# Kernel optimization log

Measured on AMD Instinct MI355X. Metric: run time of the kernel, lower is better.

Reference implementation:

```python
import math
import jax, jax.numpy as jnp
from jax import lax
import numpy as np

D_MODEL = 1024
BATCH = 8
SEQ = 4096
DEPTH = 4

N_MIXERS = 3
REL_BUCKETS = 32
REL_EXACT = REL_BUCKETS // 2
REL_MAX_DIST = 128
ATTN_HEADS = 16
HEAD_DIM = D_MODEL // ATTN_HEADS
NSA_KV_HEADS = 4
NSA_QPG = ATTN_HEADS // NSA_KV_HEADS
CMP_STRIDE = 16
CMP_LEN = 2 * CMP_STRIDE
CMP_HIDDEN = 2 * HEAD_DIM
SEL_BLOCK = 64
SEL_COUNT = 16
NSA_WINDOW = 512
NSA_QBLOCK = 64
NSA_IN = ATTN_HEADS * HEAD_DIM + 6 * NSA_KV_HEADS * HEAD_DIM + 3 * ATTN_HEADS
HGRN_HEADS = 8
HGRN_KDIM = D_MODEL // HGRN_HEADS
HGRN_VDIM = D_MODEL // HGRN_HEADS
HGRN_CHUNK = 64
SWA_KV_HEADS = 2
SWA_QPG = ATTN_HEADS // SWA_KV_HEADS
SWA_WINDOW = 128
SWA_BLOCK = SWA_WINDOW
SWA_IN = ATTN_HEADS * HEAD_DIM + 2 * SWA_KV_HEADS * HEAD_DIM
D_FF = 2816
LN_EPS = 1e-5
RMS_EPS = 1e-6
NEG_INF = -1e30
N_NSA = len(range(0, DEPTH, N_MIXERS))
N_HGRN = len(range(1, DEPTH, N_MIXERS))
N_SWA = len(range(2, DEPTH, N_MIXERS))


F32 = jnp.float32


def _layer_norm(x, g, b):
    xf = x.astype(F32)
    mu = jnp.mean(xf, axis=-1, keepdims=True)
    xc = xf - mu
    var = jnp.mean(xc * xc, axis=-1, keepdims=True)
    return (xc * lax.rsqrt(var + LN_EPS) * g.astype(F32) + b.astype(F32)).astype(x.dtype)


def _swiglu(x, w_gate, w_up, w_down):
    return (jax.nn.silu(x @ w_gate) * (x @ w_up)) @ w_down


def _t5_bucket(dist):
    n = jnp.maximum(dist, 0)
    nf = jnp.maximum(n, 1).astype(F32)
    large = REL_EXACT + (jnp.log(nf / REL_EXACT) / math.log(REL_MAX_DIST / REL_EXACT)
                         * (REL_BUCKETS - REL_EXACT)).astype(jnp.int32)
    return jnp.where(n < REL_EXACT, n, jnp.minimum(large, REL_BUCKETS - 1))


def _rel_bias(table, dist):
    return jnp.moveaxis(table[_t5_bucket(dist)], -1, 0).astype(F32)


def _masked_softmax(logits, valid):
    p = jax.nn.softmax(jnp.where(valid, logits.astype(F32), NEG_INF), axis=-1)
    return jnp.where(valid, p, 0.0)


def _lower_bounds(lb_param):
    sm = jax.nn.softmax(lb_param.astype(F32), axis=0)
    return jnp.cumsum(sm, axis=0) - sm[0]


def _nsa(x, w_in, w_out, cmp_pos, cmp_w1, cmp_w2, rel_bias):
    B, T, _ = x.shape
    dt = x.dtype
    G, Q, Dh = NSA_KV_HEADS, NSA_QPG, HEAD_DIM
    n_cmp = T // CMP_STRIDE - 1
    n_blk = T // SEL_BLOCK
    n_sel = min(SEL_COUNT, n_blk)
    n_qb = T // NSA_QBLOCK
    scale = Dh ** -0.5
    kvw = G * Dh
    h = x @ w_in
    sizes = [ATTN_HEADS * Dh] + [kvw] * 6
    q, k_c, v_c, k_s, v_s, k_w, v_w, gate = jnp.split(h, np.cumsum(sizes).tolist(), axis=-1)

    def heads(z):
        return z.reshape(B, T, G, Dh)

    def compress(z, pos, w1, w2):
        ch = heads(z).reshape(B, T // CMP_STRIDE, CMP_STRIDE, G, Dh)
        blk = jnp.concatenate([ch[:, :-1], ch[:, 1:]], axis=2) + pos[:, None, :]
        hid = jax.nn.gelu(jnp.einsum('bnlgd,lde->bnge', blk, w1))
        return jnp.einsum('bnge,ed->bgnd', hid, w2)

    kc = compress(k_c, cmp_pos[0], cmp_w1[0], cmp_w2[0])
    vc = compress(v_c, cmp_pos[1], cmp_w1[1], cmp_w2[1])
    cmp_end = CMP_STRIDE * jnp.arange(n_cmp, dtype=jnp.int32) + CMP_LEN - 1
    ci = np.arange(n_cmp)[:, None]
    bj = np.arange(n_blk)[None, :]
    overlap = jnp.asarray(((CMP_STRIDE * ci < SEL_BLOCK * (bj + 1)) &
                           (CMP_STRIDE * ci + CMP_LEN > SEL_BLOCK * bj)).astype(np.float32))

    def sel_blocks(z):
        return heads(z).reshape(B, n_blk, SEL_BLOCK, G, Dh).transpose(0, 3, 1, 2, 4)

    ks, vs = sel_blocks(k_s), sel_blocks(v_s)

    def win_keys(z):
        return jnp.pad(heads(z).transpose(0, 2, 1, 3), ((0, 0), (0, 0), (NSA_WINDOW, 0), (0, 0)))

    kw, vw = win_keys(k_w), win_keys(v_w)
    q_blocks = q.reshape(B, n_qb, NSA_QBLOCK, G, Q, Dh).transpose(1, 0, 3, 4, 2, 5)
    g_blocks = jax.nn.sigmoid(gate.astype(F32)).reshape(B, n_qb, NSA_QBLOCK, G, Q, 3).transpose(1, 0, 3, 4, 2, 5)
    bi = jnp.arange(B)[:, None, None, None]
    gi = jnp.arange(G)[None, :, None, None]
    tab_g = rel_bias.reshape(REL_BUCKETS, G, Q).transpose(1, 0, 2)
    blk_ids = jnp.arange(n_blk, dtype=jnp.int32)
    tok_in_blk = jnp.arange(SEL_BLOCK, dtype=jnp.int32)
    win_off = jnp.arange(NSA_WINDOW + NSA_QBLOCK, dtype=jnp.int32)

    def block(args):
        qb, gb, qi = args
        t = qi * NSA_QBLOCK + jnp.arange(NSA_QBLOCK, dtype=jnp.int32)
        d_c = t[:, None] - cmp_end[None, :]
        l_c = (jnp.einsum('bgqtd,bgnd->bgqtn', qb, kc).astype(F32) * scale
               + _rel_bias(rel_bias, d_c).reshape(G, Q, NSA_QBLOCK, n_cmp))
        p_c = _masked_softmax(l_c, d_c >= 0)
        o_c = jnp.einsum('bgqtn,bgnd->bgqtd', p_c.astype(dt), vc)
        imp = jnp.einsum('bgqtn,nj->bgtj', p_c, overlap)
        cur = (t // SEL_BLOCK)[:, None]
        forced = (blk_ids == 0) | (blk_ids == cur) | (blk_ids == cur - 1)
        imp = jnp.where(blk_ids > cur, -1e9, jnp.where(forced, 1e9, imp))
        _, idx = lax.top_k(imp, n_sel)
        k_g = ks[bi, gi, idx].reshape(B, G, NSA_QBLOCK, n_sel * SEL_BLOCK, Dh)
        v_g = vs[bi, gi, idx].reshape(B, G, NSA_QBLOCK, n_sel * SEL_BLOCK, Dh)
        pos = (idx[..., None] * SEL_BLOCK + tok_in_blk).reshape(B, G, NSA_QBLOCK, n_sel * SEL_BLOCK)
        d_s = t[:, None] - pos
        b_s = tab_g[gi, _t5_bucket(d_s)].transpose(0, 1, 4, 2, 3).astype(F32)
        l_s = jnp.einsum('bgqtd,bgtsd->bgqts', qb, k_g).astype(F32) * scale + b_s
        p_s = _masked_softmax(l_s, (d_s >= 0)[:, :, None])
        o_s = jnp.einsum('bgqts,bgtsd->bgqtd', p_s.astype(dt), v_g)
        start = qi * NSA_QBLOCK
        k_wb = lax.dynamic_slice_in_dim(kw, start, NSA_WINDOW + NSA_QBLOCK, axis=2)
        v_wb = lax.dynamic_slice_in_dim(vw, start, NSA_WINDOW + NSA_QBLOCK, axis=2)
        s_abs = start - NSA_WINDOW + win_off
        d_w = t[:, None] - s_abs[None, :]
        valid_w = (d_w >= 0) & (d_w < NSA_WINDOW) & (s_abs >= 0)[None, :]
        l_w = (jnp.einsum('bgqtd,bgsd->bgqts', qb, k_wb).astype(F32) * scale
               + _rel_bias(rel_bias, d_w).reshape(G, Q, NSA_QBLOCK, NSA_WINDOW + NSA_QBLOCK))
        p_w = _masked_softmax(l_w, valid_w)
        o_w = jnp.einsum('bgqts,bgsd->bgqtd', p_w.astype(dt), v_wb)
        return (gb[..., 0:1] * o_c + gb[..., 1:2] * o_s + gb[..., 2:3] * o_w).astype(dt)

    o = lax.map(block, (q_blocks, g_blocks, jnp.arange(n_qb, dtype=jnp.int32)))
    o = o.transpose(1, 0, 4, 2, 3, 5).reshape(B, T, D_MODEL)
    return o @ w_out


def _hgrn2(x, w_in, w_out, norm_gain, lb):
    B, T, _ = x.shape
    H, K, V, C = HGRN_HEADS, HGRN_KDIM, HGRN_VDIM, HGRN_CHUNK
    n_ch = T // C
    h = (x @ w_in).astype(F32)
    zq, zf, zi, zg = jnp.split(h, 4, axis=-1)
    lbf = lb.astype(F32)
    q = jax.nn.silu(zq)
    log_f = jnp.logaddexp(jnp.log(lbf), jnp.log1p(-lbf) + jax.nn.log_sigmoid(zf))
    k = (1.0 - lbf) * jax.nn.sigmoid(-zf)

    def chunks(z, d):
        return z.reshape(B, n_ch, C, H, d).transpose(1, 0, 3, 2, 4)

    causal = jnp.tril(jnp.ones((C, C), dtype=bool))[None, None, :, :, None]

    def step(S, inp):
        qc, kc, vc, gc = inp
        bcum = jnp.cumsum(gc, axis=2)
        o_inter = jnp.einsum('bhck,bhkv->bhcv', qc * jnp.exp(bcum), S)
        diff = jnp.where(causal, bcum[:, :, :, None, :] - bcum[:, :, None, :, :], -jnp.inf)
        a = jnp.einsum('bhtk,bhsk,bhtsk->bhts', qc, kc, jnp.exp(diff))
        o_intra = jnp.einsum('bhts,bhsv->bhtv', a, vc)
        b_last = bcum[:, :, -1]
        S_new = (jnp.exp(b_last)[..., None] * S
                 + jnp.einsum('bhsk,bhsv->bhkv', kc * jnp.exp(b_last[:, :, None] - bcum), vc))
        return S_new, o_inter + o_intra

    S0 = jnp.zeros((B, H, K, V), F32)
    _, o = lax.scan(step, S0, (chunks(q, K), chunks(k, K), chunks(zi, V), chunks(log_f, K)))
    o = o.transpose(1, 0, 3, 2, 4).reshape(B, T, H, V)
    o = o * lax.rsqrt(jnp.mean(o * o, axis=-1, keepdims=True) + RMS_EPS) * norm_gain.astype(F32)
    o = o * jax.nn.silu(zg.reshape(B, T, H, V))
    return o.reshape(B, T, D_MODEL).astype(x.dtype) @ w_out


def _swa(x, w_in, w_out, sinks, rel_bias):
    B, T, _ = x.shape
    nb = T // SWA_BLOCK
    Kv, Q, Dh, L = SWA_KV_HEADS, SWA_QPG, HEAD_DIM, SWA_BLOCK
    scale = Dh ** -0.5
    h = x @ w_in
    q, k, v = jnp.split(h, [ATTN_HEADS * Dh, ATTN_HEADS * Dh + Kv * Dh], axis=-1)
    q = q.reshape(B, nb, L, Kv, Q, Dh)

    def band(z):
        z = jnp.pad(z.reshape(B, T, Kv, Dh), ((0, 0), (L, 0), (0, 0), (0, 0))).reshape(B, nb + 1, L, Kv, Dh)
        return jnp.concatenate([z[:, :-1], z[:, 1:]], axis=2)

    kb, vb = band(k), band(v)
    tl = jnp.arange(L, dtype=jnp.int32)
    sl = jnp.arange(2 * L, dtype=jnp.int32)
    dist = tl[:, None] + L - sl[None, :]
    bias = _rel_bias(rel_bias, dist).reshape(Kv, Q, L, 2 * L)
    abs_s = jnp.arange(nb, dtype=jnp.int32)[:, None] * L - L + sl[None, :]
    valid = ((dist >= 0) & (dist < SWA_WINDOW))[None] & (abs_s >= 0)[:, None, :]
    logits = jnp.einsum('bntgqd,bnsgd->bngqts', q, kb).astype(F32) * scale + bias
    logits = jnp.where(valid[None, :, None, None], logits, NEG_INF)
    sink = sinks.astype(F32).reshape(Kv, Q)[None, None, :, :, None, None]
    m = jnp.maximum(jnp.max(logits, axis=-1, keepdims=True), sink)
    e = jnp.exp(logits - m)
    p = e / (jnp.sum(e, axis=-1, keepdims=True) + jnp.exp(sink - m))
    o = jnp.einsum('bngqts,bnsgd->bntgqd', p.astype(x.dtype), vb).reshape(B, T, D_MODEL)
    return o @ w_out


def setup_inputs(seed: int = 0) -> dict:
    key = jax.random.key(seed)
    ks = jax.random.split(key, 22)
    beta = (8.0 * DEPTH) ** -0.25
    D = D_MODEL

    def nrm(k, shape, scale):
        return jax.random.normal(k, shape, F32) * scale

# ... rest of the reference not shown
```

## Files before the change

kernel.hip:

```cpp
#include <hip/hip_runtime.h>
#include <hip/hip_cooperative_groups.h>
#include <cstdio>
namespace cg = cooperative_groups;

typedef unsigned short bf16_t;
typedef short bf16x8 __attribute__((ext_vector_type(8)));
typedef short s16x4 __attribute__((ext_vector_type(4)));
typedef float f32x4 __attribute__((ext_vector_type(4)));
typedef float f32x16 __attribute__((ext_vector_type(16)));
typedef unsigned u32x2 __attribute__((ext_vector_type(2)));
typedef unsigned u32x4 __attribute__((ext_vector_type(4)));
#define LAS __attribute__((address_space(3)))
#define DI __device__ __forceinline__

constexpr int MTOK = 32768, DM = 1024, DFF = 2816, SEQ = 4096, NB = 8;
constexpr float ALPHA = 1.681792830507429f;
constexpr size_t MiB = 1ull << 20;
constexpr size_t W_GU1 = 0, W_D1 = 11534336, W_GU2 = 17301504, W_D2 = 28835840, W_IN = 34603008, W_OUT = 42991616,
                 W_W1T = 45088768, W_W2T = 46137344, W_C = 46170112;
constexpr size_t C_GU1 = W_C, C_GU2 = C_GU1 + 2 * 5632 * 4, C_IN = C_GU2 + 2 * 5632 * 4, C_POSB = C_IN + 2 * 4096 * 4,
                 C_LBV = C_POSB + 2 * 256 * 4, C_BTAB = C_LBV + 1024 * 4, C_END = C_BTAB + 16 * 132 * 4;
constexpr size_t WS_TB = 48 * MiB, WS_BIG = 112 * MiB, WS_O = 432 * MiB, WS_MISC = 496 * MiB;
constexpr size_t WS_DSTATS = WS_MISC, WS_STATS = WS_DSTATS + 262144, WS_SUMSQ = WS_STATS + 3 * MiB, WS_KC = WS_SUMSQ + 1 * MiB, WS_VC = WS_KC + 1 * MiB, WS_BAR = WS_VC + 1 * MiB,
                 WS_G13 = WS_BAR + 16384, WS_B13 = WS_G13 + 13 * 4096, WS_END = WS_B13 + 13 * 4096;
static_assert(C_END <= 48 * MiB, "weights region");
constexpr int LDS_BYTES = 144 * 1024;

struct P {
  const float *x, *rel_bias, *ln_gain, *ln_bias, *f1g, *f1u, *f1d, *f2g, *f2u, *f2d, *nsa_win, *nsa_wout, *nsa_pos, *nsa_w1, *nsa_w2,
      *hg_win, *hg_wout, *hg_gain, *hg_lb, *swa_win, *swa_wout, *swa_sinks;
  float* out; unsigned char* ws;
  int rep_nsa, rep_conv, rep_cmp, rep_misc, rep_down, rep_hg, rep_epi, rep_pad;
};

DI unsigned pk2(float a, float b) { typedef __bf16 bf2 __attribute__((ext_vector_type(2))); bf2 v; v[0] = (__bf16)a; v[1] = (__bf16)b; return __builtin_bit_cast(unsigned, v); }
DI bf16_t f2bf(float a) { return __builtin_bit_cast(unsigned short, (__bf16)a); }
DI float bf2f(bf16_t v) { return __uint_as_float(((unsigned)v) << 16); }
DI int lane_id_() { int l; asm volatile("v_mbcnt_lo_u32_b32 %0, -1, 0\n\tv_mbcnt_hi_u32_b32 %0, -1, %0" : "=v"(l)); return l; }
DI void lds_barrier() { asm volatile("s_waitcnt lgkmcnt(0)\n\ts_barrier" ::: "memory"); }
DI float sigmoidf_(float v) { return __builtin_amdgcn_rcpf(1.0f + __builtin_amdgcn_exp2f(-1.4426950408889634f * v)); }


#define XB_TMO      128
#define XB_XCNT(j)  (256  + 64 * (j))
#define XB_XSUB(j)  (1280 + 64 * (j))
#define XB_XGEN(j)  (2304 + 64 * (j))
#define XB_TOP      3328
#define XB_TOPGEN   3392
#define XCD_BAR_WORDS 3456
#define XB_SPIN_CAP (1u << 20)
// ... 71 lines not shown
  int tid_ = wv * 64 + lane_id_(); asm volatile("" : "+v"(tid_)); const int tid = tid_, wid = __builtin_amdgcn_readfirstlane(tid >> 6), lane = tid & 63, wr = wid >> 2, wc = wid & 3, fr = lane & 15, fq = lane >> 4;
  const int K = g.K, nt = K / BK;
  unsigned voffA[2];
#pragma unroll
  for (int i = 0; i < 2; ++i) { int R, C; stage_rc(tid * 16 + i * 8192, R, C); voffA[i] = (unsigned)(R * K + C) * 2u; }
  const size_t kstep = (size_t)(BK * 2), hstep = (size_t)HALF * K * 2, tstep = 2 * hstep;
  const unsigned ldsw = (unsigned)wid * 1024u;
  const int aoff = lds_byte(wr * 64 + fr, fq * 8), boff = lds_byte(wc * 32 + fr, fq * 8);
#define PG8_SA(b, h) (((b) * 2 + (h)) * HTB)
#define PG8_SB(b, h) ((4 + (b) * 2 + (h)) * HTB)
#define PG8_STAGE(bufoff, gbase, voff) do { _Pragma("unroll") for (int _i = 0; _i < 2; ++_i) \
    __builtin_amdgcn_global_load_lds((const unsigned*)((const char*)(gbase) + (voff)[_i]), (LAS unsigned*)(lds + (bufoff) + ldsw + _i * 8192), 16, 0, 0); } while (0)
#define PG8_LDA(dst, b, h) do { _Pragma("unroll") for (int m = 0; m < 4; ++m) _Pragma("unroll") for (int k = 0; k < 2; ++k) dst[m][k] = *(const LAS bf16x8*)(lds + PG8_SA(b, h) + aoff + m * 2048 + k * 1024); } while (0)
#define PG8_LDB(dst, b, h) do { _Pragma("unroll") for (int n = 0; n < 2; ++n) _Pragma("unroll") for (int k = 0; k < 2; ++k) dst[n][k] = *(const LAS bf16x8*)(lds + PG8_SB(b, h) + boff + n * 2048 + k * 1024); } while (0)
#define PG8_MMA(ai, bj, At, Bt) do { __builtin_amdgcn_s_setprio(1); _Pragma("unroll") for (int m = 0; m < 4; ++m) _Pragma("unroll") for (int n = 0; n < 2; ++n) _Pragma("unroll") for (int k = 0; k < 2; ++k) \
    acc[ai][bj][m][n] = __builtin_amdgcn_mfma_f32_16x16x32_bf16(Bt[n][k], At[m][k], acc[ai][bj][m][n], 0, 0, 0); __builtin_amdgcn_s_setprio(0); } while (0)
#define PG8_WAIT_V(n) asm volatile("s_waitcnt vmcnt(" #n ")" ::: "memory")
#define PG8_WAIT_L(n) asm volatile("s_waitcnt lgkmcnt(" #n ")" ::: "memory")
#define PG8_BAR __builtin_amdgcn_s_barrier()
#define PG8_SCHED __builtin_amdgcn_sched_barrier(0)
  Unit cur, nxt; int ui = 0;
  if (!S.next(0, cur)) return;
  f32x4 acc[2][2][4][2];
#pragma unroll
  for (int a = 0; a < 2; ++a)
#pragma unroll
    for (int b = 0; b < 2; ++b)
#pragma unroll
      for (int m = 0; m < 4; ++m)
#pragma unroll
        for (int n = 0; n < 2; ++n) acc[a][b][m][n] = (f32x4){0.f, 0.f, 0.f, 0.f};
// ... 59 lines not shown
    float ra[8], rb[8];
#pragma unroll
    for (int i = 0; i < 8; ++i) { float mu, rstd; row_affine(stats, u.pm * 256 + (i >> 2) * 128 + wr * 64 + (i & 3) * 16 + fr, ra[i], rb[i], mu, rstd); }
#pragma unroll
    for (int ai = 0; ai < 2; ++ai)
#pragma unroll
      for (int m = 0; m < 4; ++m) {
        const int row = u.pm * 256 + ai * 128 + wr * 64 + m * 16 + fr; const float a = ra[ai * 4 + m], bb = rb[ai * 4 + m];
        u32x4 w;
#pragma unroll
        for (int n = 0; n < 2; ++n) {
          const f32x4 gv = acc[ai][0][m][n] * a + c1g[n] * bb + c2g[n], uv = acc[ai][1][m][n] * a + c1u[n] * bb + c2u[n];
          float h[4];
#pragma unroll
          for (int j = 0; j < 4; ++j) h[j] = gv[j] * sigmoidf_(gv[j]) * uv[j];
          w[2 * n] = pk2(h[0], h[1]); w[2 * n + 1] = pk2(h[2], h[3]);
        }
        *(u32x4*)(H + (size_t)row * DFF + hcol) = w;
        asm volatile("" ::: "memory");
      }
  }
};
struct EpiRes {
  float* T; const float* Tin; const float* stats_prev; const float* g; const float* b; float* stats_new; bf16_t* tb; float scale; int reps;
  DI void operator()(const f32x4 (&acc)[2][2][4][2], const pg8::Unit& u, int wr, int wc, int fr, int fq) const {
    const int col0 = u.pn * 256 + wc * 32 + 8 * fq;
    float rmu[8], rrs[8];
#pragma unroll
    for (int i = 0; i < 8; ++i) { float a, bb; row_affine(stats_prev, u.pm * 256 + (i >> 2) * 128 + wr * 64 + (i & 3) * 16 + fr, a, bb, rmu[i], rrs[i]); }
#pragma unroll
    for (int ai = 0; ai < 2; ++ai)
#pragma unroll
      for (int mp = 0; mp < 2; ++mp) {
        f32x4 tpv[2][2][2];
#pragma unroll
        for (int mm = 0; mm < 2; ++mm)
#pragma unroll
          for (int bj = 0; bj < 2; ++bj)
#pragma unroll
            for (int n = 0; n < 2; ++n) tpv[mm][bj][n] = *(const f32x4*)(Tin + (size_t)(u.pm * 256 + ai * 128 + wr * 64 + (2 * mp + mm) * 16 + fr) * DM + col0 + bj * 128 + 4 * n);
#pragma unroll
        for (int mm = 0; mm < 2; ++mm) {
          const int m = 2 * mp + mm, row = u.pm * 256 + ai * 128 + wr * 64 + m * 16 + fr; const float mu = rmu[ai * 4 + m], rstd = rrs[ai * 4 + m];
          float rs = 0.f, rq = 0.f;
#pragma unroll
          for (int bj = 0; bj < 2; ++bj) {
            u32x4 w;
#pragma unroll
            for (int n = 0; n < 2; ++n) {
              const size_t off = (size_t)row * DM + col0 + bj * 128 + 4 * n;
              f32x4 tp = tpv[mm][bj][n];
              tp = (tp - mu) * rstd * (*(const f32x4*)(g + col0 + bj * 128 + 4 * n)) + *(const f32x4*)(b + col0 + bj * 128 + 4 * n);
              const f32x4 tn = tp * ALPHA + acc[ai][bj][m][n] * scale;
              *(f32x4*)(T + off) = tn;
              w[2 * n] = pk2(tn[0], tn[1]); w[2 * n + 1] = pk2(tn[2], tn[3]);
              rs += tn[0] + tn[1] + tn[2] + tn[3]; rq += tn[0] * tn[0] + tn[1] * tn[1] + tn[2] * tn[2] + tn[3] * tn[3];
            }
            *(u32x4*)(tb + (size_t)row * DM + col0 + bj * 128) = w;
          }
          rs += __shfl_xor(rs, 16); rs += __shfl_xor(rs, 32); rq += __shfl_xor(rq, 16); rq += __shfl_xor(rq, 32);
          if (fq == 0) { atomicAdd(stats_new + 2 * row, rs); atomicAdd(stats_new + 2 * row + 1, rq); }
        }
        asm volatile("" ::: "memory");
      }
  }
};
struct EpiIn {
  int mode; bf16_t* h; int ld; const float* stats; const float* c1; const float* c2; const float* lbv;
  bf16_t *hq, *hk, *hv, *hg; _Float16* hlf; int reps;
  template <int SECT>
  DI void body(const f32x4 (&acc)[2][2][4][2], const pg8::Unit& u, int wr, int wc, int fr, int fq) const {
    const int col0 = u.pn * 256 + wc * 32 + 8 * fq;
#pragma unroll
    for (int ai = 0; ai < 2; ++ai)
#pragma unroll
      for (int m = 0; m < 4; ++m) {
        const int row = u.pm * 256 + ai * 128 + wr * 64 + m * 16 + fr; float a, bb, mu, rstd; row_affine(stats, row, a, bb, mu, rstd);
#pragma unroll
        for (int bj = 0; bj < 2; ++bj) {
// ... 33 lines not shown
DI void conv_strip(int wv, LAS unsigned char* lds, const float* src, int ldn, int K, int n0, int nvalid, bf16_t* dst, int dstrow0, const float* g, const float* b, float* c1, float* c2, bool perm = true, int kbeg = 0, int kend = -1) {
  if (kend < 0) kend = K;
  LAS bf16_t* tile = (LAS bf16_t*)lds;
  LAS float* red = (LAS float*)(lds + 64 * 72 * 2);
  int tid_ = wv * 64 + lane_id_(); asm volatile("" : "+v"(tid_)); const int tid = tid_, kr = tid >> 4, nc = (tid & 15) * 4;
  const bool colok = (n0 + nc) < nvalid;
  float s1[4] = {0.f, 0.f, 0.f, 0.f}, s2[4] = {0.f, 0.f, 0.f, 0.f};
  f32x4 w[2];
#pragma unroll
  for (int rr = 0; rr < 2; ++rr) w[rr] = colok ? *(const f32x4*)(src + (size_t)(kbeg + kr + rr * 32) * ldn + n0 + nc) : (f32x4){0.f, 0.f, 0.f, 0.f};
  for (int k0 = kbeg; k0 < kend; k0 += 64) {
    lds_barrier();
#pragma unroll
    for (int rr = 0; rr < 2; ++rr) { const int k = k0 + kr + rr * 32; const float gk = g ? g[k] : 1.0f, bk = b ? b[k] : 0.0f;
#pragma unroll
      for (int j = 0; j < 4; ++j) { const bf16_t v = f2bf(w[rr][j] * gk); tile[(nc + j) * 72 + kr + rr * 32] = v; s1[j] += bf2f(v); s2[j] += bk * w[rr][j]; } }
    if (k0 + 64 < kend) {
#pragma unroll
      for (int rr = 0; rr < 2; ++rr) w[rr] = colok ? *(const f32x4*)(src + (size_t)(k0 + 64 + kr + rr * 32) * ldn + n0 + nc) : (f32x4){0.f, 0.f, 0.f, 0.f};
    }
    lds_barrier();
    { const int n = tid >> 3, kc = (tid & 7) * 8; const int cc = n & 31, slot = (n & 32) + (perm ? 16 * ((cc >> 2) & 1) + 4 * (cc >> 3) + (cc & 3) : cc);
      *(u32x4*)(dst + (size_t)(dstrow0 + slot) * K + k0 + kc) = *(const LAS u32x4*)(tile + n * 72 + kc); }
  }
  if (c1) {
    __syncthreads();
#pragma unroll
    for (int j = 0; j < 4; ++j) { red[kr * 64 + nc + j] = s1[j]; red[2048 + kr * 64 + nc + j] = s2[j]; }
    __syncthreads();
    if (tid < 128) { const int n = tid & 63, which = tid >> 6; float s = 0.f; for (int i = 0; i < 32; ++i) s += red[which * 2048 + i * 64 + n]; (which ? c2 : c1)[dstrow0 + n] = s; }
  }
// ... 34 lines not shown
    } else {
      const int s = j - 272 - nin - 16;
      if (s < 4) { const int kv = s >> 1, st = s & 1; float* pb = (float*)(ws + C_POSB) + kv * 256;
        conv_strip(wv, lds, p.nsa_w1 + ((size_t)slot * 2 + kv) * 2048 * 128, 128, 2048, st * 64, 128, (bf16_t*)(ws + W_W1T) + (size_t)kv * 128 * 2048, st * 64, nullptr, p.nsa_pos + ((size_t)slot * 2 + kv) * 2048, pb + 128, pb, false); }
      else { const int kv = s - 4; conv_strip(wv, lds, p.nsa_w2 + ((size_t)slot * 2 + kv) * 128 * 64, 64, 128, 0, 64, (bf16_t*)(ws + W_W2T) + (size_t)kv * 64 * 128, 0, nullptr, nullptr, nullptr, nullptr, false); }
    }
  }
}

DI void init_phase(int wv, const P& p_) {
  P p = p_; { size_t z_ = 0; asm volatile("" : "+s"(z_)); p.ws = p_.ws + z_; }
  int tid_ = wv * 64 + lane_id_(); asm volatile("" : "+v"(tid_)); const size_t gtid = (size_t)blockIdx.x * 512 + tid_, gsz = (size_t)gridDim.x * 512;
  for (size_t i = gtid; i < (4 * MiB) / 16; i += gsz) ((f32x4*)(p.ws + WS_STATS))[i] = (f32x4){0.f, 0.f, 0.f, 0.f};
  for (size_t i = gtid; i < (size_t)MTOK; i += gsz) { ((float*)(p.ws + WS_DSTATS))[2 * i] = 0.f; ((float*)(p.ws + WS_DSTATS))[2 * i + 1] = 1024.0f * (1.0f - 1e-5f); }
  if (gtid < 13 * 1024) { ((float*)(p.ws + WS_G13))[gtid] = gtid < 1024 ? 1.0f : p.ln_gain[gtid - 1024]; ((float*)(p.ws + WS_B13))[gtid] = gtid < 1024 ? 0.0f : p.ln_bias[gtid - 1024]; }
  for (size_t i = gtid; i < (size_t)MTOK * DM / 4; i += gsz) { const f32x4 v = ((const f32x4*)p.x)[i]; u32x2 w; w.x = pk2(v[0], v[1]); w.y = pk2(v[2], v[3]); ((u32x2*)(p.ws + WS_TB))[i] = w; }
  if (gtid < 16 * 132) { const int hd = (int)gtid / 132, d = (int)gtid % 132; int bk;
    if (d < 16) bk = d; else { const float v = logf((float)d / 16.0f) / 2.0794415416798357f * 16.0f; bk = 16 + (int)v; if (bk > 31 || d >= 128) bk = 31; }
    ((float*)(p.ws + C_BTAB))[gtid] = p.rel_bias[bk * 16 + hd]; }
  if (gtid < 1024) { const float a0 = p.hg_lb[gtid], a1 = p.hg_lb[1024 + gtid], a2 = p.hg_lb[2048 + gtid], a3 = p.hg_lb[3072 + gtid];
    const float mx = fmaxf(fmaxf(a0, a1), fmaxf(a2, a3)); const float e0 = expf(a0 - mx), e1 = expf(a1 - mx), e2 = expf(a2 - mx), e3 = expf(a3 - mx);
    ((float*)(p.ws + C_LBV))[gtid] = e1 / (e0 + e1 + e2 + e3); }
}

DI void final_ln(int wv, const P& p_, const float* stats, const float* g, const float* b) {
  P p = p_; { size_t z_ = 0; asm volatile("" : "+s"(z_)); p.ws = p_.ws + z_; }
  int tid_ = wv * 64 + lane_id_(); asm volatile("" : "+v"(tid_)); const size_t gtid = (size_t)blockIdx.x * 512 + tid_, gsz = (size_t)gridDim.x * 512;
  for (size_t i = gtid; i < (size_t)MTOK * DM / 4; i += gsz) {
    const int row = (int)(i >> 8), c = (int)(i & 255) * 4; float a, bb, mu, rstd; row_affine(stats, row, a, bb, mu, rstd);
    const f32x4 v = ((const f32x4*)p.out)[i]; ((f32x4*)p.out)[i] = (v - mu) * rstd * (*(const f32x4*)(g + c)) + *(const f32x4*)(b + c);
  }
}
#define MFMA32(a, b, c) __builtin_amdgcn_mfma_f32_32x32x16_bf16((a), (b), (c), 0, 0, 0)
#define MFMA16(a, b, c) __builtin_amdgcn_mfma_f32_16x16x32_bf16((a), (b), (c), 0, 0, 0)
DI int crow(int reg, int h) { return (reg & 3) + 8 * (reg >> 2) + 4 * h; }
constexpr int KS_STRIDE = 72;

struct KVRegs { u32x4 k; bf16x8 v; };
DI void kv_load(KVRegs& r, const bf16_t* kg, const bf16_t* vg, size_t ldg, int tid) {
  asm volatile("" : "+v"(tid));
  const int key = tid >> 3, d8 = (tid & 7) * 8;
  r.k = *(const u32x4*)(kg + (size_t)key * ldg + d8); r.v = *(const bf16x8*)(vg + (size_t)key * ldg + d8);
}
DI void kv_store(const KVRegs& r, LAS bf16_t* Ks, LAS bf16_t* Vt, int vstride, int vcol0, int tid) {
  asm volatile("" : "+v"(tid));
// ... 316 lines not shown
        __syncthreads();
        if (j < qi) { const size_t go = (size_t)(b * SEQ + (j + 1) * 64) * ld + g * 64; kv_load(kvr, hb + go + 2048, hb + go + 2304, ld, tid); }
        attn_tile(KsB[buf], VtB[buf], 68, qf, O, m, l, t, tw, 8, r, h, j * 64, 1, 512, true, btl);
        buf ^= 1;
      }
      const float lt = l + __shfl_xor(l, 32); const float sc = lt > 0.f ? gw / lt : 0.f;
#pragma unroll
      for (int dt = 0; dt < 2; ++dt)
#pragma unroll
        for (int reg = 0; reg < 16; ++reg) O[dt][reg] = OUTL[(dt * 16 + reg) * 512 + tid] + sc * O[dt][reg];
    }
    bf16_t* op = ob + (size_t)(b * SEQ + t) * DM + head * 64;
#pragma unroll
    for (int dt = 0; dt < 2; ++dt)
#pragma unroll
      for (int i4 = 0; i4 < 4; ++i4) { u32x2 w; w.x = pk2(O[dt][4 * i4], O[dt][4 * i4 + 1]); w.y = pk2(O[dt][4 * i4 + 2], O[dt][4 * i4 + 3]); *(u32x2*)(op + dt * 32 + 8 * i4 + 4 * h) = w; }
  }
}

DI void swa_attn_phase(int wv, const P& p_, int slot, LAS unsigned char* lds) {
  P p = p_; { size_t z_ = 0; asm volatile("" : "+s"(z_)); p.ws = p_.ws + z_; }
  const bf16_t* hb = (const bf16_t*)(p.ws + WS_BIG); const int ld = 1280;
  bf16_t* ob = (bf16_t*)(p.ws + WS_O);
  LAS bf16_t* KsB[2] = {(LAS bf16_t*)lds, (LAS bf16_t*)(lds + 17920)}; LAS bf16_t* VtB[2] = {(LAS bf16_t*)(lds + 9216), (LAS bf16_t*)(lds + 17920 + 9216)};
  LAS float* BT = (LAS float*)(lds + 35840);
  int tid_ = wv * 64 + lane_id_(); asm volatile("" : "+v"(tid_)); const int tid = tid_, wid = tid >> 6, lane = tid & 63, r = lane & 31, h = lane >> 5, tl = r >> 3, hd = r & 7;
  int buf = 0;
  for (int it = blockIdx.x; it < 2048; it += gridDim.x) {
    const int b = it >> 8, kv = (it >> 7) & 1, t0 = (it & 127) * 32;
    const int tw = t0 + 4 * wid, t = tw + tl, head = kv * 8 + hd;
    const int lo = t0 - 127, first = lo <= 0 ? 0 : (lo >> 6), last = (t0 + 31) >> 6;
// ... 8 lines not shown
    float m = p.swa_sinks[slot * 16 + head] * 1.4426950408889634f, l = (h == 0) ? 1.0f : 0.0f;
    f32x16 O[2]; zero_o(O);
#pragma unroll 1
    for (int j = first; j <= last; ++j) {
      kv_store(kvr, KsB[buf], VtB[buf], 68, 0, tid);
      __syncthreads();
      if (j < last) { const size_t go = (size_t)(b * SEQ + (j + 1) * 64) * ld + kv * 64; kv_load(kvr, hb + go + 1024, hb + go + 1152, ld, tid); }
      attn_tile(KsB[buf], VtB[buf], 68, qf, O, m, l, t, tw, 4, r, h, j * 64, 1, 128, true, btl);
      buf ^= 1;
    }
    const float lt = l + __shfl_xor(l, 32); const float sc = 1.0f / lt;
    bf16_t* op = ob + (size_t)(b * SEQ + t) * DM + head * 64;
#pragma unroll
    for (int dt = 0; dt < 2; ++dt)
#pragma unroll
      for (int i4 = 0; i4 < 4; ++i4) { u32x2 w; w.x = pk2(sc * O[dt][4 * i4], sc * O[dt][4 * i4 + 1]); w.y = pk2(sc * O[dt][4 * i4 + 2], sc * O[dt][4 * i4 + 3]); *(u32x2*)(op + dt * 32 + 8 * i4 + 4 * h) = w; }
  }
}
constexpr size_t HG_Q = WS_BIG, HG_K = WS_BIG + 64 * MiB, HG_V = WS_BIG + 128 * MiB, HG_G = WS_BIG + 192 * MiB, HG_LF = WS_BIG + 256 * MiB;
DI void hgrn_scan_phase(int wv, const P& p_, LAS unsigned char* lds, float* sumsq) {
  P p = p_; { size_t z_ = 0; asm volatile("" : "+s"(z_)); p.ws = p_.ws + z_; }
  const bf16_t* hq = (const bf16_t*)(p.ws + HG_Q); const bf16_t* hk = (const bf16_t*)(p.ws + HG_K); const bf16_t* hv = (const bf16_t*)(p.ws + HG_V);
  const _Float16* hlf = (const _Float16*)(p.ws + HG_LF);
  bf16_t* oraw = (bf16_t*)(p.ws + WS_TB);
  LAS bf16_t* Q = (LAS bf16_t*)lds; LAS bf16_t* Kr = (LAS bf16_t*)(lds + 17408); LAS float* BC = (LAS float*)(lds + 34816); LAS bf16_t* KDT = (LAS bf16_t*)(lds + 68608);
  LAS bf16_t* VT = (LAS bf16_t*)(lds + 87040); LAS bf16_t* ST = (LAS bf16_t*)(lds + 91648); LAS bf16_t* AB = (LAS bf16_t*)(lds + 100352);
  LAS float* SEG = (LAS float*)(lds + 109568); LAS float* DEC = (LAS float*)(lds + 111616); LAS _Float16* LF = (LAS _Float16*)(lds + 112128);
  int tid_ = wv * 64 + lane_id_(); asm volatile("" : "+v"(tid_)); const int tid = tid_, wid = tid >> 6, lane = tid & 63, fr = lane & 15, fq = lane >> 4;
  for (int it = blockIdx.x; it < 256; it += gridDim.x) {
    const int b = it >> 5, hh = (it >> 2) & 7, vq = it & 3;
    __syncthreads();
    for (int i = tid; i < 32 * 136 / 2; i += 512) ((LAS unsigned*)ST)[i] = 0u;
    f32x4 sreg[2]; sreg[0] = (f32x4){0.f, 0.f, 0.f, 0.f}; sreg[1] = sreg[0];
    u32x4 pq[2], pkk[2], plf[2], pv;
    const size_t gb = (size_t)(b * SEQ) * 1024 + hh * 128;
    auto prefetch = [&](int c) {
#pragma unroll
      for (int i = 0; i < 2; ++i) { const int idx = tid + 512 * i, row = idx >> 4, c8 = (idx & 15) * 8; const size_t off = gb + (size_t)(c * 64 + row) * 1024 + c8;
        pq[i] = *(const u32x4*)(hq + off); pkk[i] = *(const u32x4*)(hk + off); plf[i] = *(const u32x4*)(hlf + off); }
// ... 88 lines not shown
        sreg[0] *= dc; sreg[1] *= dc;
#pragma unroll
        for (int k2 = 0; k2 < 2; ++k2) {
          const bf16x8 af = *(const LAS bf16x8*)(KDT + (16 * wid + fr) * 72 + 32 * k2 + 8 * fq);
#pragma unroll
          for (int v2 = 0; v2 < 2; ++v2) { const bf16x8 vb = *(const LAS bf16x8*)(VT + (16 * v2 + fr) * 72 + 32 * k2 + 8 * fq); sreg[v2] = MFMA16(af, vb, sreg[v2]); }
        }
#pragma unroll
        for (int v2 = 0; v2 < 2; ++v2) { u32x2 w; w.x = pk2(sreg[v2][0], sreg[v2][1]); w.y = pk2(sreg[v2][2], sreg[v2][3]); *(LAS u32x2*)(ST + (16 * v2 + fr) * 136 + 16 * wid + 4 * fq) = w; }
      }
    }
  }
}
DI void hgrn_norm_phase(int wv, const P& p_, int slot) {
  P p = p_; { size_t z_ = 0; asm volatile("" : "+s"(z_)); p.ws = p_.ws + z_; }
  const bf16_t* oraw = (const bf16_t*)(p.ws + WS_TB); const bf16_t* hg = (const bf16_t*)(p.ws + HG_G); const float* sumsq = (const float*)(p.ws + WS_SUMSQ);
  bf16_t* ob = (bf16_t*)(p.ws + WS_O); const float* gain = p.hg_gain + slot * 128;
  int tid_ = wv * 64 + lane_id_(); asm volatile("" : "+v"(tid_)); const size_t gtid = (size_t)blockIdx.x * 512 + tid_, gsz = (size_t)gridDim.x * 512;
  for (size_t i = gtid; i < (size_t)MTOK * 1024 / 8; i += gsz) {
    const size_t e = i * 8; const int row = (int)(e >> 10), col = (int)(e & 1023), hh = col >> 7, vv = col & 127;
    const float rs = rsqrtf(sumsq[(size_t)row * 8 + hh] * (1.0f / 128.0f) + 1e-6f);
    const bf16x8 o8 = *(const bf16x8*)(oraw + e), g8 = *(const bf16x8*)(hg + e);
    u32x4 w;
#pragma unroll
    for (int j = 0; j < 4; ++j) w[j] = pk2(bf2f((bf16_t)o8[2 * j]) * rs * gain[vv + 2 * j] * bf2f((bf16_t)g8[2 * j]), bf2f((bf16_t)o8[2 * j + 1]) * rs * gain[vv + 2 * j + 1] * bf2f((bf16_t)g8[2 * j + 1]));
    *(u32x4*)(ob + e) = w;
  }
}
#define REP_NSA 1
#define REP_CONV 1
#define REP_CMP 1
#define REP_MISC 1
#define REP_DOWN 1
#define REP_HG 1
#define REP_EPI 1
#ifndef SKIP_MIXERS
#define SKIP_MIXERS 0
#endif
__global__ void __launch_bounds__(512, 2) mega_fwd(P p) {
  extern __shared__ __attribute__((aligned(16))) unsigned char lds_raw[];
// ... 37 lines not shown
          for (int rep = 0; rep < p.rep_cmp; ++rep) nsa_compress_phase(wv, p, lds);
          GSYNC();
          for (int rep = 0; rep < p.rep_nsa; ++rep) { if (rep) GSYNC(); nsa_attn_phase(wv, p, lds); }
        }
        else if (kind == 1) {
          for (int rep = p.rep_hg - 1; rep >= 0; --rep) hgrn_scan_phase(wv, p, lds, (float*)(ws + (rep ? WS_KC : WS_SUMSQ)));
          GSYNC(); hgrn_norm_phase(wv, p, slot); }
        else {
          for (int rep = 0; rep < p.rep_misc; ++rep) swa_attn_phase(wv, p, slot, lds);
        }
#endif
        GSYNC();
        gr.A = ob; gr.Bt = (const bf16_t*)(ws + W_OUT); gr.M = MTOK; gr.N = DM; gr.K = DM; scale = 1.0f;
      }
      pg8::StaticOrder S2; S2.init(gr.M, gr.N, gridDim.x, blockIdx.x);
      EpiRes R; R.reps = 1; R.T = p.out; R.Tin = lnp >= 0 ? p.out : p.x; R.stats_prev = stp; R.g = (const float*)(ws + WS_G13) + (size_t)(lnp + 1) * DM; R.b = (const float*)(ws + WS_B13) + (size_t)(lnp + 1) * DM;
      R.stats_new = stats + (size_t)(lnp + 1) * MTOK * 2; R.tb = tb; R.scale = scale;
      for (int rep = (s != 1 ? p.rep_down : 1) - 1; rep >= 0; --rep) {
        if (rep) { R.T = (float*)(ws + WS_BIG + 192 * MiB); R.tb = (bf16_t*)(ws + WS_O); R.stats_new = (float*)(ws + WS_KC); }
        else { R.T = p.out; R.tb = tb; R.stats_new = stats + (size_t)(lnp + 1) * MTOK * 2; }
        pg8::gemm_phase(wv, lds, gr, S2, R);
        GSYNC();
      }
    }
  }
  final_ln(wv, p, (float*)(ws + WS_STATS) + (size_t)11 * MTOK * 2, p.ln_gain + 11 * DM, p.ln_bias + 11 * DM);
}

extern "C" void kernel_launch(void* const* d_in, const int* in_sizes, int n_in, void* d_out, int out_size, void* d_ws, size_t ws_size, hipStream_t stream) {
  static int grid = 0;
  if (grid == 0) {
    if (n_in != 22 || ws_size < WS_END) { fprintf(stderr, "kernel_launch: unexpected n_in %d / ws_size %zu (need %zu)\n", n_in, ws_size, (size_t)WS_END); grid = -1; return; }
    int dev = 0, cus = 0, per_cu = 0;
    hipGetDevice(&dev); hipDeviceGetAttribute(&cus, hipDeviceAttributeMultiprocessorCount, dev);
    if (hipFuncSetAttribute((const void*)mega_fwd, hipFuncAttributeMaxDynamicSharedMemorySize, LDS_BYTES) != hipSuccess) { fprintf(stderr, "hipFuncSetAttribute failed\n"); grid = -1; return; }
// ... 17 lines not shown
```

Baseline: 9.180 ms.

## Keep residual stream only in fp16 and switch GEMMs to f16 MFMA

The fp32 residual buffer is removed. The residual now lives only in the half-precision token buffer, which each residual GEMM epilogue reads and rewrites in place, and the final LayerNorm reads it from there. To keep the extra mantissa bits, the shared GEMM moves from bf16 to f16 MFMA, and all its operands (converted weights, SwiGLU hidden, attention outputs, HGRN-normed output, input cast) are packed as fp16. This removes a large fp32 read and write per residual update. The HGRN raw-output scratch moves into the output buffer. The risk is reduced dynamic range (fp16 overflow in the residual or FFN hidden) and precision loss from storing the residual in 16 bits.

```diff
diff --git a/kernel.hip b/kernel.hip
--- a/kernel.hip
+++ b/kernel.hip
@@ -6,6 +6,7 @@
 typedef unsigned short bf16_t;
 typedef short bf16x8 __attribute__((ext_vector_type(8)));
 typedef short s16x4 __attribute__((ext_vector_type(4)));
+typedef _Float16 half8 __attribute__((ext_vector_type(8)));
 typedef float f32x4 __attribute__((ext_vector_type(4)));
 typedef float f32x16 __attribute__((ext_vector_type(16)));
 typedef unsigned u32x2 __attribute__((ext_vector_type(2)));
@@ -34,6 +35,9 @@
 };
 
 DI unsigned pk2(float a, float b) { typedef __bf16 bf2 __attribute__((ext_vector_type(2))); bf2 v; v[0] = (__bf16)a; v[1] = (__bf16)b; return __builtin_bit_cast(unsigned, v); }
+DI unsigned pkh2(float a, float b) { typedef _Float16 h2 __attribute__((ext_vector_type(2))); h2 v; v[0] = (_Float16)a; v[1] = (_Float16)b; return __builtin_bit_cast(unsigned, v); }
+DI bf16_t f2h(float a) { return __builtin_bit_cast(unsigned short, (_Float16)a); }
+DI float h2f(bf16_t v) { return (float)__builtin_bit_cast(_Float16, v); }
 DI bf16_t f2bf(float a) { return __builtin_bit_cast(unsigned short, (__bf16)a); }
 DI float bf2f(bf16_t v) { return __uint_as_float(((unsigned)v) << 16); }
 DI int lane_id_() { int l; asm volatile("v_mbcnt_lo_u32_b32 %0, -1, 0\n\tv_mbcnt_hi_u32_b32 %0, -1, %0" : "=v"(l)); return l; }
@@ -135,7 +139,7 @@
 #define PG8_LDA(dst, b, h) do { _Pragma("unroll") for (int m = 0; m < 4; ++m) _Pragma("unroll") for (int k = 0; k < 2; ++k) dst[m][k] = *(const LAS bf16x8*)(lds + PG8_SA(b, h) + aoff + m * 2048 + k * 1024); } while (0)
 #define PG8_LDB(dst, b, h) do { _Pragma("unroll") for (int n = 0; n < 2; ++n) _Pragma("unroll") for (int k = 0; k < 2; ++k) dst[n][k] = *(const LAS bf16x8*)(lds + PG8_SB(b, h) + boff + n * 2048 + k * 1024); } while (0)
 #define PG8_MMA(ai, bj, At, Bt) do { __builtin_amdgcn_s_setprio(1); _Pragma("unroll") for (int m = 0; m < 4; ++m) _Pragma("unroll") for (int n = 0; n < 2; ++n) _Pragma("unroll") for (int k = 0; k < 2; ++k) \
-    acc[ai][bj][m][n] = __builtin_amdgcn_mfma_f32_16x16x32_bf16(Bt[n][k], At[m][k], acc[ai][bj][m][n], 0, 0, 0); __builtin_amdgcn_s_setprio(0); } while (0)
+    acc[ai][bj][m][n] = __builtin_amdgcn_mfma_f32_16x16x32_f16(__builtin_bit_cast(half8, Bt[n][k]), __builtin_bit_cast(half8, At[m][k]), acc[ai][bj][m][n], 0, 0, 0); __builtin_amdgcn_s_setprio(0); } while (0)
 #define PG8_WAIT_V(n) asm volatile("s_waitcnt vmcnt(" #n ")" ::: "memory")
 #define PG8_WAIT_L(n) asm volatile("s_waitcnt lgkmcnt(" #n ")" ::: "memory")
 #define PG8_BAR __builtin_amdgcn_s_barrier()
@@ -225,7 +229,7 @@
           float h[4];
 #pragma unroll
           for (int j = 0; j < 4; ++j) h[j] = gv[j] * sigmoidf_(gv[j]) * uv[j];
-          w[2 * n] = pk2(h[0], h[1]); w[2 * n + 1] = pk2(h[2], h[3]);
+          w[2 * n] = pkh2(h[0], h[1]); w[2 * n + 1] = pkh2(h[2], h[3]);
         }
         *(u32x4*)(H + (size_t)row * DFF + hcol) = w;
         asm volatile("" ::: "memory");
@@ -233,47 +237,43 @@
   }
 };
 struct EpiRes {
-  float* T; const float* Tin; const float* stats_prev; const float* g; const float* b; float* stats_new; bf16_t* tb; float scale; int reps;
+  const float* stats_prev; const float* g; const float* b; float* stats_new; bf16_t* tb; float scale; int reps;
   DI void operator()(const f32x4 (&acc)[2][2][4][2], const pg8::Unit& u, int wr, int wc, int fr, int fq) const {
     const int col0 = u.pn * 256 + wc * 32 + 8 * fq;
     float rmu[8], rrs[8];
 #pragma unroll
     for (int i = 0; i < 8; ++i) { float a, bb; row_affine(stats_prev, u.pm * 256 + (i >> 2) * 128 + wr * 64 + (i & 3) * 16 + fr, a, bb, rmu[i], rrs[i]); }
 #pragma unroll
-    for (int ai = 0; ai < 2; ++ai)
-#pragma unroll
-      for (int mp = 0; mp < 2; ++mp) {
-        f32x4 tpv[2][2][2];
-#pragma unroll
-        for (int mm = 0; mm < 2; ++mm)
-#pragma unroll
-          for (int bj = 0; bj < 2; ++bj)
-#pragma unroll
-            for (int n = 0; n < 2; ++n) tpv[mm][bj][n] = *(const f32x4*)(Tin + (size_t)(u.pm * 256 + ai * 128 + wr * 64 + (2 * mp + mm) * 16 + fr) * DM + col0 + bj * 128 + 4 * n);
-#pragma unroll
-        for (int mm = 0; mm < 2; ++mm) {
-          const int m = 2 * mp + mm, row = u.pm * 256 + ai * 128 + wr * 64 + m * 16 + fr; const float mu = rmu[ai * 4 + m], rstd = rrs[ai * 4 + m];
-          float rs = 0.f, rq = 0.f;
-#pragma unroll
-          for (int bj = 0; bj < 2; ++bj) {
-            u32x4 w;
-#pragma unroll
-            for (int n = 0; n < 2; ++n) {
-              const size_t off = (size_t)row * DM + col0 + bj * 128 + 4 * n;
-              f32x4 tp = tpv[mm][bj][n];
-              tp = (tp - mu) * rstd * (*(const f32x4*)(g + col0 + bj * 128 + 4 * n)) + *(const f32x4*)(b + col0 + bj * 128 + 4 * n);
-              const f32x4 tn = tp * ALPHA + acc[ai][bj][m][n] * scale;
-              *(f32x4*)(T + off) = tn;
-              w[2 * n] = pk2(tn[0], tn[1]); w[2 * n + 1] = pk2(tn[2], tn[3]);
-              rs += tn[0] + tn[1] + tn[2] + tn[3]; rq += tn[0] * tn[0] + tn[1] * tn[1] + tn[2] * tn[2] + tn[3] * tn[3];
-            }
-            *(u32x4*)(tb + (size_t)row * DM + col0 + bj * 128) = w;
+    for (int ai = 0; ai < 2; ++ai) {
+      half8 tpv[4][2];
+#pragma unroll
+      for (int m = 0; m < 4; ++m)
+#pragma unroll
+        for (int bj = 0; bj < 2; ++bj) tpv[m][bj] = *(const half8*)(tb + (size_t)(u.pm * 256 + ai * 128 + wr * 64 + m * 16 + fr) * DM + col0 + bj * 128);
+#pragma unroll
+      for (int m = 0; m < 4; ++m) {
+        const int row = u.pm * 256 + ai * 128 + wr * 64 + m * 16 + fr; const float mu = rmu[ai * 4 + m], rstd = rrs[ai * 4 + m];
+        float rs = 0.f, rq = 0.f;
+#pragma unroll
+        for (int bj = 0; bj < 2; ++bj) {
+          u32x4 w;
+#pragma unroll
+          for (int n = 0; n < 2; ++n) {
+            f32x4 tp;
+#pragma unroll
+            for (int j = 0; j < 4; ++j) tp[j] = (float)tpv[m][bj][4 * n + j];
+            tp = (tp - mu) * rstd * (*(const f32x4*)(g + col0 + bj * 128 + 4 * n)) + *(const f32x4*)(b + col0 + bj * 128 + 4 * n);
+            const f32x4 tn = tp * ALPHA + acc[ai][bj][m][n] * scale;
+            w[2 * n] = pkh2(tn[0], tn[1]); w[2 * n + 1] = pkh2(tn[2], tn[3]);
+            rs += tn[0] + tn[1] + tn[2] + tn[3]; rq += tn[0] * tn[0] + tn[1] * tn[1] + tn[2] * tn[2] + tn[3] * tn[3];
           }
-          rs += __shfl_xor(rs, 16); rs += __shfl_xor(rs, 32); rq += __shfl_xor(rq, 16); rq += __shfl_xor(rq, 32);
-          if (fq == 0) { atomicAdd(stats_new + 2 * row, rs); atomicAdd(stats_new + 2 * row + 1, rq); }
+          *(u32x4*)(tb + (size_t)row * DM + col0 + bj * 128) = w;
         }
-        asm volatile("" ::: "memory");
-      }
+        rs += __shfl_xor(rs, 16); rs += __shfl_xor(rs, 32); rq += __shfl_xor(rq, 16); rq += __shfl_xor(rq, 32);
+        if (fq == 0) { atomicAdd(stats_new + 2 * row, rs); atomicAdd(stats_new + 2 * row + 1, rq); }
+      }
+      asm volatile("" ::: "memory");
+    }
   }
 };
 struct EpiIn {
@@ -337,7 +337,7 @@
 #pragma unroll
     for (int rr = 0; rr < 2; ++rr) { const int k = k0 + kr + rr * 32; const float gk = g ? g[k] : 1.0f, bk = b ? b[k] : 0.0f;
 #pragma unroll
-      for (int j = 0; j < 4; ++j) { const bf16_t v = f2bf(w[rr][j] * gk); tile[(nc + j) * 72 + kr + rr * 32] = v; s1[j] += bf2f(v); s2[j] += bk * w[rr][j]; } }
+      for (int j = 0; j < 4; ++j) { const bf16_t v = perm ? f2h(w[rr][j] * gk) : f2bf(w[rr][j] * gk); tile[(nc + j) * 72 + kr + rr * 32] = v; s1[j] += perm ? h2f(v) : bf2f(v); s2[j] += bk * w[rr][j]; } }
     if (k0 + 64 < kend) {
 #pragma unroll
       for (int rr = 0; rr < 2; ++rr) w[rr] = colok ? *(const f32x4*)(src + (size_t)(k0 + 64 + kr + rr * 32) * ldn + n0 + nc) : (f32x4){0.f, 0.f, 0.f, 0.f};
@@ -402,7 +402,7 @@
   for (size_t i = gtid; i < (4 * MiB) / 16; i += gsz) ((f32x4*)(p.ws + WS_STATS))[i] = (f32x4){0.f, 0.f, 0.f, 0.f};
   for (size_t i = gtid; i < (size_t)MTOK; i += gsz) { ((float*)(p.ws + WS_DSTATS))[2 * i] = 0.f; ((float*)(p.ws + WS_DSTATS))[2 * i + 1] = 1024.0f * (1.0f - 1e-5f); }
   if (gtid < 13 * 1024) { ((float*)(p.ws + WS_G13))[gtid] = gtid < 1024 ? 1.0f : p.ln_gain[gtid - 1024]; ((float*)(p.ws + WS_B13))[gtid] = gtid < 1024 ? 0.0f : p.ln_bias[gtid - 1024]; }
-  for (size_t i = gtid; i < (size_t)MTOK * DM / 4; i += gsz) { const f32x4 v = ((const f32x4*)p.x)[i]; u32x2 w; w.x = pk2(v[0], v[1]); w.y = pk2(v[2], v[3]); ((u32x2*)(p.ws + WS_TB))[i] = w; }
+  for (size_t i = gtid; i < (size_t)MTOK * DM / 4; i += gsz) { const f32x4 v = ((const f32x4*)p.x)[i]; u32x2 w; w.x = pkh2(v[0], v[1]); w.y = pkh2(v[2], v[3]); ((u32x2*)(p.ws + WS_TB))[i] = w; }
   if (gtid < 16 * 132) { const int hd = (int)gtid / 132, d = (int)gtid % 132; int bk;
     if (d < 16) bk = d; else { const float v = logf((float)d / 16.0f) / 2.0794415416798357f * 16.0f; bk = 16 + (int)v; if (bk > 31 || d >= 128) bk = 31; }
     ((float*)(p.ws + C_BTAB))[gtid] = p.rel_bias[bk * 16 + hd]; }
@@ -416,7 +416,8 @@
   int tid_ = wv * 64 + lane_id_(); asm volatile("" : "+v"(tid_)); const size_t gtid = (size_t)blockIdx.x * 512 + tid_, gsz = (size_t)gridDim.x * 512;
   for (size_t i = gtid; i < (size_t)MTOK * DM / 4; i += gsz) {
     const int row = (int)(i >> 8), c = (int)(i & 255) * 4; float a, bb, mu, rstd; row_affine(stats, row, a, bb, mu, rstd);
-    const f32x4 v = ((const f32x4*)p.out)[i]; ((f32x4*)p.out)[i] = (v - mu) * rstd * (*(const f32x4*)(g + c)) + *(const f32x4*)(b + c);
+    const u32x2 hv = ((const u32x2*)(p.ws + WS_TB))[i]; typedef _Float16 h4 __attribute__((ext_vector_type(4))); const h4 hh = __builtin_bit_cast(h4, hv);
+    const f32x4 v = {(float)hh[0], (float)hh[1], (float)hh[2], (float)hh[3]}; ((f32x4*)p.out)[i] = (v - mu) * rstd * (*(const f32x4*)(g + c)) + *(const f32x4*)(b + c);
   }
 }
 #define MFMA32(a, b, c) __builtin_amdgcn_mfma_f32_32x32x16_bf16((a), (b), (c), 0, 0, 0)
@@ -763,7 +764,7 @@
 #pragma unroll
     for (int dt = 0; dt < 2; ++dt)
 #pragma unroll
-      for (int i4 = 0; i4 < 4; ++i4) { u32x2 w; w.x = pk2(O[dt][4 * i4], O[dt][4 * i4 + 1]); w.y = pk2(O[dt][4 * i4 + 2], O[dt][4 * i4 + 3]); *(u32x2*)(op + dt * 32 + 8 * i4 + 4 * h) = w; }
+      for (int i4 = 0; i4 < 4; ++i4) { u32x2 w; w.x = pkh2(O[dt][4 * i4], O[dt][4 * i4 + 1]); w.y = pkh2(O[dt][4 * i4 + 2], O[dt][4 * i4 + 3]); *(u32x2*)(op + dt * 32 + 8 * i4 + 4 * h) = w; }
   }
 }
 
@@ -802,7 +803,7 @@
 #pragma unroll
     for (int dt = 0; dt < 2; ++dt)
 #pragma unroll
-      for (int i4 = 0; i4 < 4; ++i4) { u32x2 w; w.x = pk2(sc * O[dt][4 * i4], sc * O[dt][4 * i4 + 1]); w.y = pk2(sc * O[dt][4 * i4 + 2], sc * O[dt][4 * i4 + 3]); *(u32x2*)(op + dt * 32 + 8 * i4 + 4 * h) = w; }
+      for (int i4 = 0; i4 < 4; ++i4) { u32x2 w; w.x = pkh2(sc * O[dt][4 * i4], sc * O[dt][4 * i4 + 1]); w.y = pkh2(sc * O[dt][4 * i4 + 2], sc * O[dt][4 * i4 + 3]); *(u32x2*)(op + dt * 32 + 8 * i4 + 4 * h) = w; }
   }
 }
 constexpr size_t HG_Q = WS_BIG, HG_K = WS_BIG + 64 * MiB, HG_V = WS_BIG + 128 * MiB, HG_G = WS_BIG + 192 * MiB, HG_LF = WS_BIG + 256 * MiB;
@@ -810,7 +811,7 @@
   P p = p_; { size_t z_ = 0; asm volatile("" : "+s"(z_)); p.ws = p_.ws + z_; }
   const bf16_t* hq = (const bf16_t*)(p.ws + HG_Q); const bf16_t* hk = (const bf16_t*)(p.ws + HG_K); const bf16_t* hv = (const bf16_t*)(p.ws + HG_V);
   const _Float16* hlf = (const _Float16*)(p.ws + HG_LF);
-  bf16_t* oraw = (bf16_t*)(p.ws + WS_TB);
+  bf16_t* oraw = (bf16_t*)p.out;
   LAS bf16_t* Q = (LAS bf16_t*)lds; LAS bf16_t* Kr = (LAS bf16_t*)(lds + 17408); LAS float* BC = (LAS float*)(lds + 34816); LAS bf16_t* KDT = (LAS bf16_t*)(lds + 68608);
   LAS bf16_t* VT = (LAS bf16_t*)(lds + 87040); LAS bf16_t* ST = (LAS bf16_t*)(lds + 91648); LAS bf16_t* AB = (LAS bf16_t*)(lds + 100352);
   LAS float* SEG = (LAS float*)(lds + 109568); LAS float* DEC = (LAS float*)(lds + 111616); LAS _Float16* LF = (LAS _Float16*)(lds + 112128);
@@ -929,7 +930,7 @@
 }
 DI void hgrn_norm_phase(int wv, const P& p_, int slot) {
   P p = p_; { size_t z_ = 0; asm volatile("" : "+s"(z_)); p.ws = p_.ws + z_; }
-  const bf16_t* oraw = (const bf16_t*)(p.ws + WS_TB); const bf16_t* hg = (const bf16_t*)(p.ws + HG_G); const float* sumsq = (const float*)(p.ws + WS_SUMSQ);
+  const bf16_t* oraw = (const bf16_t*)p.out; const bf16_t* hg = (const bf16_t*)(p.ws + HG_G); const float* sumsq = (const float*)(p.ws + WS_SUMSQ);
   bf16_t* ob = (bf16_t*)(p.ws + WS_O); const float* gain = p.hg_gain + slot * 128;
   int tid_ = wv * 64 + lane_id_(); asm volatile("" : "+v"(tid_)); const size_t gtid = (size_t)blockIdx.x * 512 + tid_, gsz = (size_t)gridDim.x * 512;
   for (size_t i = gtid; i < (size_t)MTOK * 1024 / 8; i += gsz) {
@@ -938,7 +939,7 @@
     const bf16x8 o8 = *(const bf16x8*)(oraw + e), g8 = *(const bf16x8*)(hg + e);
     u32x4 w;
 #pragma unroll
-    for (int j = 0; j < 4; ++j) w[j] = pk2(bf2f((bf16_t)o8[2 * j]) * rs * gain[vv + 2 * j] * bf2f((bf16_t)g8[2 * j]), bf2f((bf16_t)o8[2 * j + 1]) * rs * gain[vv + 2 * j + 1] * bf2f((bf16_t)g8[2 * j + 1]));
+    for (int j = 0; j < 4; ++j) w[j] = pkh2(bf2f((bf16_t)o8[2 * j]) * rs * gain[vv + 2 * j] * bf2f((bf16_t)g8[2 * j]), bf2f((bf16_t)o8[2 * j + 1]) * rs * gain[vv + 2 * j + 1] * bf2f((bf16_t)g8[2 * j + 1]));
     *(u32x4*)(ob + e) = w;
   }
 }
@@ -1006,11 +1007,10 @@
         gr.A = ob; gr.Bt = (const bf16_t*)(ws + W_OUT); gr.M = MTOK; gr.N = DM; gr.K = DM; scale = 1.0f;
       }
       pg8::StaticOrder S2; S2.init(gr.M, gr.N, gridDim.x, blockIdx.x);
-      EpiRes R; R.reps = 1; R.T = p.out; R.Tin = lnp >= 0 ? p.out : p.x; R.stats_prev = stp; R.g = (const float*)(ws + WS_G13) + (size_t)(lnp + 1) * DM; R.b = (const float*)(ws + WS_B13) + (size_t)(lnp + 1) * DM;
+      EpiRes R; R.reps = 1; R.stats_prev = stp; R.g = (const float*)(ws + WS_G13) + (size_t)(lnp + 1) * DM; R.b = (const float*)(ws + WS_B13) + (size_t)(lnp + 1) * DM;
       R.stats_new = stats + (size_t)(lnp + 1) * MTOK * 2; R.tb = tb; R.scale = scale;
       for (int rep = (s != 1 ? p.rep_down : 1) - 1; rep >= 0; --rep) {
-        if (rep) { R.T = (float*)(ws + WS_BIG + 192 * MiB); R.tb = (bf16_t*)(ws + WS_O); R.stats_new = (float*)(ws + WS_KC); }
-        else { R.T = p.out; R.tb = tb; R.stats_new = stats + (size_t)(lnp + 1) * MTOK * 2; }
+        R.tb = tb; R.stats_new = stats + (size_t)(lnp + 1) * MTOK * 2;
         pg8::gemm_phase(wv, lds, gr, S2, R);
         GSYNC();
       }
```

After: 8.914 ms. -2.9%, faster.
